# Kernel tuning notes

Hardware: AMD Instinct MI355X
Metric: run time of the kernel (lower is better)

## Reference

```python
import jax, jax.numpy as jnp
from jax import lax
import numpy as np


D_MODEL = 1024
BATCH = 8
SEQ = 8192
DEPTH = 1

N_Q_HEADS = 16
N_KV_HEADS = 4
HEAD_DIM = 64
WINDOW = 128
ATTN_BLOCK = 128
ROPE_THETA = 500000.0
ROPE_DIM = HEAD_DIM // 4
HGRN_HEADS = 8
HGRN_DK = 128
HGRN_DV = 128
HGRN_CHUNK = 64
D_FF = 2816
ATTN_WIDTH = N_Q_HEADS * HEAD_DIM
KV_WIDTH = N_KV_HEADS * HEAD_DIM
HGRN_KWIDTH = HGRN_HEADS * HGRN_DK
HGRN_VWIDTH = HGRN_HEADS * HGRN_DV
IN_WIDTHS = (ATTN_WIDTH, KV_WIDTH, KV_WIDTH, HGRN_KWIDTH, HGRN_KWIDTH, HGRN_VWIDTH, HGRN_VWIDTH, D_MODEL, D_MODEL)
D_IN = sum(IN_WIDTHS)
DEEPNORM_ALPHA = (2 * DEPTH) ** 0.25
DEEPNORM_BETA = (8 * DEPTH) ** -0.25
LN_EPS = 1e-5
RMS_EPS = 1e-6
NEG_INF = -1e30


def layer_norm(x, g, b):
    xf = x.astype(jnp.float32)
    mu = jnp.mean(xf, axis=-1, keepdims=True)
    var = jnp.mean(jnp.square(xf - mu), axis=-1, keepdims=True)
    y = (xf - mu) * lax.rsqrt(var + LN_EPS) * g.astype(jnp.float32) + b.astype(jnp.float32)
    return y.astype(x.dtype)


def swiglu(x, w1, w3, w2):
    return (jax.nn.silu(x @ w1) * (x @ w3)) @ w2


def rope_tables(seq_len):
    pos = jnp.arange(seq_len, dtype=jnp.float32)
    inv_freq = ROPE_THETA ** (-jnp.arange(0, ROPE_DIM, 2, dtype=jnp.float32) / ROPE_DIM)
    ang = pos[:, None] * inv_freq[None, :]
    return jnp.cos(ang)[None, :, None, :], jnp.sin(ang)[None, :, None, :]


def partial_rope(t, cos, sin):
    tf = t.astype(jnp.float32)
    half = ROPE_DIM // 2
    t1, t2, rest = tf[..., :half], tf[..., half:ROPE_DIM], tf[..., ROPE_DIM:]
    rot = jnp.concatenate([t1 * cos - t2 * sin, t2 * cos + t1 * sin, rest], axis=-1)
    return rot.astype(t.dtype)


def sliding_window_attention(q, k, v, sinks):
    B, S = q.shape[0], q.shape[1]
    nb = S // ATTN_BLOCK
    grp = N_Q_HEADS // N_KV_HEADS
    qb = q.reshape(B, nb, ATTN_BLOCK, N_KV_HEADS, grp, HEAD_DIM)

    def band(t):
        tp = jnp.pad(t, ((0, 0), (ATTN_BLOCK, 0), (0, 0), (0, 0)))
        tp = tp.reshape(B, nb + 1, ATTN_BLOCK, N_KV_HEADS, HEAD_DIM)
        return jnp.concatenate([tp[:, :-1], tp[:, 1:]], axis=2)

    kb, vb = band(k), band(v)
    scores = jnp.einsum('bnqkgd,bnskd->bnkgqs', qb, kb).astype(jnp.float32) * (HEAD_DIM ** -0.5)
    qi = jnp.arange(ATTN_BLOCK)[:, None]
    kj = jnp.arange(2 * ATTN_BLOCK)[None, :]
    blk = jnp.arange(nb)[:, None, None]
    dist = qi + ATTN_BLOCK - kj
    mask = (dist >= 0) & (dist < WINDOW) & (blk * ATTN_BLOCK + kj - ATTN_BLOCK >= 0)
    scores = jnp.where(mask[None, :, None, None], scores, NEG_INF)
    sink = sinks.astype(jnp.float32).reshape(1, 1, N_KV_HEADS, grp, 1, 1)
    m = jnp.maximum(jnp.max(scores, axis=-1, keepdims=True), sink)
    p = jnp.exp(scores - m)
    denom = jnp.sum(p, axis=-1, keepdims=True) + jnp.exp(sink - m)
    probs = (p / denom).astype(v.dtype)
    out = jnp.einsum('bnkgqs,bnskd->bnqkgd', probs, vb)
    return out.reshape(B, S, ATTN_WIDTH)


def hgrn2_recurrence(q, f_logit, v, lb):
    B, S = q.shape[0], q.shape[1]
    nc = S // HGRN_CHUNK
    lb = lb.reshape(HGRN_HEADS, HGRN_DK)
    f = lb + (1.0 - lb) * jax.nn.sigmoid(f_logit.astype(jnp.float32))
    k = 1.0 - f

    def chunks(t):
        return t.reshape(B, nc, HGRN_CHUNK, HGRN_HEADS, t.shape[-1]).transpose(0, 3, 1, 2, 4)

    qc, kc, vc = chunks(q.astype(jnp.float32)), chunks(k), chunks(v.astype(jnp.float32))
    gc = jnp.cumsum(chunks(jnp.log(f)), axis=3)
    g_last = gc[:, :, :, -1:, :]
    q_dec = qc * jnp.exp(gc)
    k_inv = kc * jnp.exp(-gc)
    k_end = kc * jnp.exp(g_last - gc)
    causal = jnp.tril(jnp.ones((HGRN_CHUNK, HGRN_CHUNK), dtype=bool))
    scores = jnp.where(causal, jnp.einsum('bhntd,bhnsd->bhnts', q_dec, k_inv), 0.0)
    o_intra = jnp.einsum('bhnts,bhnse->bhnte', scores, vc)
    upd = jnp.einsum('bhnsd,bhnse->bhnde', k_end, vc)
    decay = jnp.exp(g_last[:, :, :, 0, :])

    def step(state, inp):
        a_n, u_n = inp
        return state * a_n[..., None] + u_n, state

    s0 = jnp.zeros((B, HGRN_HEADS, HGRN_DK, HGRN_DV), jnp.float32)
    _, s_start = lax.scan(step, s0, (jnp.moveaxis(decay, 2, 0), jnp.moveaxis(upd, 2, 0)))
    s_start = jnp.moveaxis(s_start, 0, 2)
    o = o_intra + jnp.einsum('bhntd,bhnde->bhnte', q_dec, s_start)
    return o.transpose(0, 2, 3, 1, 4).reshape(B, S, HGRN_HEADS, HGRN_DV)


def token_mixer(h, w_in, b_in, sinks, lb, norm_g, w_pa, w_ph, w_out, cos, sin):
    B, S = h.shape[0], h.shape[1]
    proj = h @ w_in + b_in
    splits = np.cumsum(IN_WIDTHS)[:-1].tolist()
    q_a, k_a, v_a, f_h, q_h, i_h, og_h, gate_a, gate_h = jnp.split(proj, splits, axis=-1)
    q_a = partial_rope(q_a.reshape(B, S, N_Q_HEADS, HEAD_DIM), cos, sin)
    k_a = partial_rope(k_a.reshape(B, S, N_KV_HEADS, HEAD_DIM), cos, sin)
    v_a = v_a.reshape(B, S, N_KV_HEADS, HEAD_DIM)
    y_attn = sliding_window_attention(q_a, k_a, v_a, sinks)
    q_h = jax.nn.silu(q_h).reshape(B, S, HGRN_HEADS, HGRN_DK)
    o_h = hgrn2_recurrence(q_h, f_h.reshape(B, S, HGRN_HEADS, HGRN_DK),
                           i_h.reshape(B, S, HGRN_HEADS, HGRN_DV), lb)
    o_h = o_h * lax.rsqrt(jnp.mean(jnp.square(o_h), axis=-1, keepdims=True) + RMS_EPS) * norm_g.astype(jnp.float32)
    y_hgrn = o_h.reshape(B, S, HGRN_VWIDTH).astype(h.dtype) * jax.nn.silu(og_h)
    merged = jax.nn.sigmoid(gate_a) * (y_attn @ w_pa) + jax.nn.sigmoid(gate_h) * (y_hgrn @ w_ph)
    return merged @ w_out


def setup_inputs(seed: int = 0) -> dict:
    key = jax.random.key(seed)
    ks = jax.random.split(key, 24)

    def nrm(k, shape, scale):
        return jax.random.normal(k, shape, jnp.float32) * scale

    D = D_MODEL
    return {
        'x': nrm(ks[0], (BATCH, SEQ, D), 1.0),
        'ln1_g': 1.0 + nrm(ks[1], (DEPTH, D), 0.02),
        'ln1_b': nrm(ks[2], (DEPTH, D), 0.02),
        'ffn1_w1': nrm(ks[3], (DEPTH, D, D_FF), D ** -0.5),
        'ffn1_w3': nrm(ks[4], (DEPTH, D, D_FF), D ** -0.5),
        'ffn1_w2': nrm(ks[5], (DEPTH, D_FF, D), D_FF ** -0.5 * DEEPNORM_BETA),
        'ln2_g': 1.0 + nrm(ks[6], (DEPTH, D), 0.02),
        'ln2_b': nrm(ks[7], (DEPTH, D), 0.02),
        'w_in': nrm(ks[8], (DEPTH, D, D_IN), D ** -0.5),
        'b_in': nrm(ks[9], (DEPTH, D_IN), 0.02),
        'attn_sinks': nrm(ks[10], (DEPTH, N_Q_HEADS), 0.5),
        'hgrn_lb_logits': nrm(ks[11], (DEPTH + 1, HGRN_KWIDTH), 0.1),
        'hgrn_norm_g': 1.0 + nrm(ks[12], (DEPTH, HGRN_DV), 0.02),
        'w_proj_attn': nrm(ks[13], (DEPTH, ATTN_WIDTH, D), ATTN_WIDTH ** -0.5 * DEEPNORM_BETA),
        'w_proj_hgrn': nrm(ks[14], (DEPTH, HGRN_VWIDTH, D), HGRN_VWIDTH ** -0.5 * DEEPNORM_BETA),
        'w_out': nrm(ks[15], (DEPTH, D, D), D ** -0.5 * DEEPNORM_BETA),
        'ln3_g': 1.0 + nrm(ks[16], (DEPTH, D), 0.02),
        'ln3_b': nrm(ks[17], (DEPTH, D), 0.02),
        'ffn2_w1': nrm(ks[18], (DEPTH, D, D_FF), D ** -0.5),
        'ffn2_w3': nrm(ks[19], (DEPTH, D, D_FF), D ** -0.5),
        'ffn2_w2': nrm(ks[20], (DEPTH, D_FF, D), D_FF ** -0.5 * DEEPNORM_BETA),
    }


def reference(x, ln1_g, ln1_b, ffn1_w1, ffn1_w3, ffn1_w2, ln2_g, ln2_b, w_in, b_in,
              attn_sinks, hgrn_lb_logits, hgrn_norm_g, w_proj_attn, w_proj_hgrn, w_out,
              ln3_g, ln3_b, ffn2_w1, ffn2_w3, ffn2_w2):
    cos, sin = rope_tables(x.shape[1])
    lb_all = jnp.cumsum(jax.nn.softmax(hgrn_lb_logits.astype(jnp.float32), axis=0), axis=0)
    for l in range(DEPTH):
        x = layer_norm(DEEPNORM_ALPHA * x + 0.5 * swiglu(x, ffn1_w1[l], ffn1_w3[l], ffn1_w2[l]),
                       ln1_g[l], ln1_b[l])
        mix = token_mixer(x, w_in[l], b_in[l], attn_sinks[l], lb_all[l], hgrn_norm_g[l],
                          w_proj_attn[l], w_proj_hgrn[l], w_out[l], cos, sin)
        x = layer_norm(DEEPNORM_ALPHA * x + mix, ln2_g[l], ln2_b[l])
        x = layer_norm(DEEPNORM_ALPHA * x + 0.5 * swiglu(x, ffn2_w1[l], ffn2_w3[l], ffn2_w2[l]),
                       ln3_g[l], ln3_b[l])
    return x
```

## Files before the change

### kernel.hip

```cpp
#include <hip/hip_runtime.h>
#include <hip/hip_cooperative_groups.h>
#include <cstdio>
#include <cstdint>
#include <cmath>
namespace cg = cooperative_groups;

#ifndef MK_PER_PHASE
#define MK_PER_PHASE 0
#endif

#define LAS __attribute__((address_space(3)))
typedef unsigned short bf16_t;
typedef short bf16x8 __attribute__((ext_vector_type(8)));
typedef float f32x4 __attribute__((ext_vector_type(4)));
typedef unsigned u32x4 __attribute__((ext_vector_type(4)));
typedef unsigned u32x2 __attribute__((ext_vector_type(2)));

constexpr int D = 1024, BATCH = 8, SEQ = 8192, M = BATCH * SEQ, DFF = 2816, NPJ = 5632, NIN = 7680;
constexpr float ALPHA = 1.189207115002721f;
constexpr float LN_EPS = 1e-5f, RMS_EPS = 1e-6f;
constexpr int PC_Q = 0, PC_I = 1024, PC_F = 2048, PC_QH = 3072, PC_K = 4096, PC_V = 4352, PC_OG = 4608;

constexpr size_t MiB = 1u << 20;
constexpr size_t WS_TAB = 1 * MiB;
constexpr size_t WS_ROPE = WS_TAB, WS_LB = WS_TAB + 512 * 1024, WS_BIAS = WS_LB + 4096;
constexpr size_t WS_W13A = 2 * MiB, WS_W2A = 13 * MiB, WS_WIN = 19 * MiB, WS_WM = 34 * MiB, WS_WOUT = 38 * MiB, WS_W13B = 40 * MiB, WS_W2B = 51 * MiB;
constexpr size_t WS_XB = 64 * MiB;
constexpr size_t WS_PJ = 192 * MiB;
constexpr size_t WS_END = 896 * MiB;

__device__ __forceinline__ unsigned cvt_pk_bf16(float lo, float hi) { unsigned r; asm volatile("v_cvt_pk_bf16_f32 %0, %1, %2" : "=v"(r) : "v"(lo), "v"(hi)); return r; }
__device__ __forceinline__ float bf2f(unsigned short v) { return __uint_as_float((unsigned)v << 16); }
__device__ __forceinline__ float bflo(unsigned v) { return __uint_as_float(v << 16); }
__device__ __forceinline__ float bfhi(unsigned v) { return __uint_as_float(v & 0xffff0000u); }
__device__ __forceinline__ float sigmoidf_(float x) { return __builtin_amdgcn_rcpf(1.0f + __expf(-x)); }
__device__ __forceinline__ float siluf_(float x) { return x * sigmoidf_(x); }

namespace pg8 {
constexpr int BM = 256, BK = 64, HALF = 128, HTB = HALF * BK * 2, STAGE_BYTES = 8 * HTB, NXCD = 8, WGM = 8;
__host__ __device__ __forceinline__ int lds_byte(int r, int c) { const int st = (r >> 4) * 2 + (c >> 5), rr = r & 15, cc = c & 31, ob = rr * 64 + cc * 2; return st * 1024 + (ob ^ (((ob >> 9) & 1) << 5)); }
__host__ __device__ __forceinline__ void stage_rc(int b, int& R, int& C) { const int st = b / 1024, sb = b % 1024, swz = sb ^ (((sb >> 9) & 1) << 5); R = (st >> 1) * 16 + swz / 64; C = (st & 1) * 32 + (swz % 64) / 2; }
__host__ __device__ __forceinline__ int perm32(int rho) { const int n = rho >> 4, i = rho & 15; return 8 * (i >> 2) + 4 * n + (i & 3); }

struct Unit { int pm, pn; };
struct Gemm { const bf16_t* A; const bf16_t* Bt; int lda, ldb, K, M, N; int subA, subB; };

struct StaticOrder {
    int nM, nN, nwg, G, c;
    __host__ __device__ void init(int M_, int N_, int G_, int c_) { nM = M_ / BM; nN = N_ / BM; nwg = nM * nN; G = G_; c = c_; }
    __host__ __device__ bool next(int i, Unit& u) const {
        const long L = (long)i * G + c; if (L >= nwg) return false;
        int wgid = (int)L; { const int q = nwg / NXCD, r = nwg % NXCD, xcd = wgid % NXCD, off = wgid / NXCD; wgid = (xcd < r ? xcd * (q + 1) : r * (q + 1) + (xcd - r) * q) + off; }
        const int nig = WGM * nN, gid = wgid / nig, fm = gid * WGM, gsz = (nM - fm) < WGM ? (nM - fm) : WGM;
        u.pm = fm + ((wgid % nig) % gsz); u.pn = (wgid % nig) / gsz; return true;
    }
};

typedef f32x4 Acc[2][2][4][2];

template <class Epi>
__device__ __forceinline__ void gemm_phase(LAS unsigned char* lds, const Gemm g, const StaticOrder& S, const Epi& E) {
    const int tid = threadIdx.x, wid = __builtin_amdgcn_readfirstlane(tid >> 6), lane = tid & 63, wr = wid >> 2, wc = wid & 3, fr = lane & 15, fq = lane >> 4;
    const int K = g.K, nt = K / BK;
    unsigned voffA[2], voffB[2];
// ... 194 lines not shown
#pragma unroll
                    for (int bj = 0; bj < 2; ++bj) {
                        const bf16_t* gp = P + (size_t)(row0 + ai * HALF + m * 16) * NPJ + PC_F + u.pn * BM + bj * HALF + wc * 32 + 8 * fq;
                        const u32x4 ga = *(const u32x4*)gp, gh = *(const u32x4*)(gp + 1024);
#pragma unroll
                        for (int i = 0; i < 2; ++i) {
                            acc[ai][bj][m][0][2 * i] *= bflo(ga[i]) * __builtin_amdgcn_rcpf(bflo(gh[i])); acc[ai][bj][m][0][2 * i + 1] *= bfhi(ga[i]) * __builtin_amdgcn_rcpf(bfhi(gh[i]));
                            acc[ai][bj][m][1][2 * i] *= bflo(ga[2 + i]) * __builtin_amdgcn_rcpf(bflo(gh[2 + i])); acc[ai][bj][m][1][2 * i + 1] *= bfhi(ga[2 + i]) * __builtin_amdgcn_rcpf(bfhi(gh[2 + i]));
                        }
                    }
                    asm volatile("" ::: "memory");
                }
        } else {
#pragma unroll
            for (int ai = 0; ai < 2; ++ai)
#pragma unroll
                for (int m = 0; m < 4; ++m) {
#pragma unroll
                    for (int bj = 0; bj < 2; ++bj) {
                        const int row = row0 + ai * HALF + m * 16, c = u.pn * BM + bj * HALF + wc * 32 + 8 * fq;
                        const u32x4 gh = *(const u32x4*)(P + (size_t)row * NPJ + PC_QH + c);
                        f32x4 v0 = acc[ai][bj][m][0], v1 = acc[ai][bj][m][1];
#pragma unroll
                        for (int i = 0; i < 2; ++i) { v0[2 * i] *= bflo(gh[i]); v0[2 * i + 1] *= bfhi(gh[i]); v1[2 * i] *= bflo(gh[2 + i]); v1[2 * i + 1] *= bfhi(gh[2 + i]); }
                        *(u32x4*)(O + (size_t)row * D + c) = pack8(v0, v1);
                    }
                    asm volatile("" ::: "memory");
                }
        }
    }
};
}

constexpr int NWAVES = 8, NTHR = 512;
constexpr int LDS_BYTES = 147456;
struct Params { const float* in[21]; float* out; unsigned char* ws; float inv_freq[8]; int ph_lo, ph_hi; };
enum { I_X = 0, I_LN1G, I_LN1B, I_F1W1, I_F1W3, I_F1W2, I_LN2G, I_LN2B, I_WIN, I_BIN, I_SINKS, I_LBL, I_NORMG, I_WPA, I_WPH, I_WOUT, I_LN3G, I_LN3B, I_F2W1, I_F2W3, I_F2W2 };

__device__ __forceinline__ float wave_sum(float v) {
#pragma unroll
    for (int o = 1; o < 64; o <<= 1) v += __shfl_xor(v, o);
    return v;
}
__device__ __forceinline__ int dst_row(int mode, int c) {
    if (mode == 0) return c;
    if (mode == 1) return (c >> 7) * 256 + (c & 127);
    if (mode == 2) return (c >> 7) * 256 + 128 + (c & 127);
    if (c < 1024) return PC_Q + c;
    if (c < 1280) return PC_K + (c - 1024);
    if (c < 1536) return PC_V + (c - 1280);
    if (c < 2560) return PC_F + (c - 1536);
    if (c < 3584) return PC_QH + (c - 2560);
    if (c < 4608) return PC_I + (c - 3584);
    return c;
}
__device__ __forceinline__ void transpose_item(const float* W, int K, int N, bf16_t* WT, int ldt, int kofs, int mode, LAS float* scr, int item, int lane) {
    const int nblk = N / 32, kb = item / nblk, nb = item % nblk, k0 = 64 * kb, n0 = 32 * nb;
#pragma unroll 8
    for (int i = 0; i < 32; ++i) { const int kk = 2 * i + (lane >> 5); scr[kk * 33 + (lane & 31)] = W[(size_t)(k0 + kk) * N + n0 + (lane & 31)]; }
    asm volatile("s_waitcnt lgkmcnt(0)" ::: "memory");
    const int c = lane & 7; const int r0 = dst_row(mode, n0);
#pragma unroll
    for (int j = 0; j < 4; ++j) { const int n = (lane >> 3) + 8 * j; const LAS float* s = scr + (8 * c) * 33 + n;
        u32x4 o; o.x = cvt_pk_bf16(s[0 * 33], s[1 * 33]); o.y = cvt_pk_bf16(s[2 * 33], s[3 * 33]); o.z = cvt_pk_bf16(s[4 * 33], s[5 * 33]); o.w = cvt_pk_bf16(s[6 * 33], s[7 * 33]);
        *(u32x4*)(WT + (size_t)(r0 + n) * ldt + kofs + k0 + 8 * c) = o; }
    asm volatile("s_waitcnt lgkmcnt(0)" ::: "memory");
// ... 3 lines not shown
    f32x4 v[4]; float s = 0.f;
#pragma unroll
    for (int j = 0; j < 4; ++j) { v[j] = xr[64 * j]; s += (v[j][0] + v[j][1]) + (v[j][2] + v[j][3]); }
    const float mean = wave_sum(s) * (1.f / D); float s2 = 0.f;
#pragma unroll
    for (int j = 0; j < 4; ++j) { v[j] = v[j] - mean; s2 += (v[j][0] * v[j][0] + v[j][1] * v[j][1]) + (v[j][2] * v[j][2] + v[j][3] * v[j][3]); }
    const float rstd = 1.f / sqrtf(wave_sum(s2) * (1.f / D) + LN_EPS);
#pragma unroll
    for (int j = 0; j < 4; ++j) {
        const f32x4 gg = ((const f32x4*)g)[lane + 64 * j], bb = ((const f32x4*)bt)[lane + 64 * j];
        const f32x4 o = v[j] * rstd * gg + bb;
        xr[64 * j] = o;
        if (brow) { u32x2 w; w.x = cvt_pk_bf16(o[0], o[1]); w.y = cvt_pk_bf16(o[2], o[3]); ((u32x2*)brow)[lane + 64 * j] = w; }
    }
}

__device__ __forceinline__ void attn_unit(int b, int blk, int kvh, bf16_t* P, const float* sinks, LAS unsigned char* lds) {
    const int tid = threadIdx.x, lane = tid & 63, w = __builtin_amdgcn_readfirstlane(tid >> 6), fr = lane & 15, fq = lane >> 4;
    LAS bf16_t* Ks = (LAS bf16_t*)lds;
    LAS bf16_t* Vt = (LAS bf16_t*)(lds + 36864);
    const size_t row0 = (size_t)b * SEQ + (size_t)blk * 128;
#pragma unroll
    for (int i = 0; i < 4; ++i) {
        const int v = tid + 512 * i, kk = v >> 3, c8 = v & 7;
        u32x4 kx = (u32x4){0u, 0u, 0u, 0u}, vx = kx;
        if (blk > 0 || kk >= 128) { const bf16_t* rp = P + (row0 + kk - 128) * NPJ + kvh * 64 + c8 * 8; kx = *(const u32x4*)(rp + PC_K); vx = *(const u32x4*)(rp + PC_V); }
        *(LAS u32x4*)(Ks + kk * 72 + c8 * 8) = kx;
#pragma unroll
        for (int j = 0; j < 8; ++j) Vt[(c8 * 8 + j) * 260 + kk] = (bf16_t)(vx[j >> 1] >> (16 * (j & 1)));
    }
    __syncthreads();
    const int g = w >> 1, half = w & 1, hq = kvh * 4 + g;
    const float sink = sinks[hq];
    for (int mi = 0; mi < 4; ++mi) {
        const int t0 = 64 * half + 16 * mi;
        const bf16_t* qp = P + (row0 + t0 + fr) * NPJ + PC_Q + hq * 64 + fq * 8;
        const bf16x8 q0 = *(const bf16x8*)qp, q1 = *(const bf16x8*)(qp + 32);
        f32x4 s[12];
#pragma unroll
        for (int kt = 0; kt < 3; ++kt)
#pragma unroll
            for (int nt = 0; nt < 4; ++nt) {
                const int kk0 = 64 * (half + kt) + 16 * nt;
                const bf16x8 a0 = *(const LAS bf16x8*)(Ks + (kk0 + fr) * 72 + fq * 8), a1 = *(const LAS bf16x8*)(Ks + (kk0 + fr) * 72 + 32 + fq * 8);
                f32x4 a = (f32x4){0.f, 0.f, 0.f, 0.f};
                a = __builtin_amdgcn_mfma_f32_16x16x32_bf16(a0, q0, a, 0, 0, 0);
                a = __builtin_amdgcn_mfma_f32_16x16x32_bf16(a1, q1, a, 0, 0, 0);
                s[kt * 4 + nt] = a;
            }
        const int t = t0 + fr;
        float mx = -1e30f;
#pragma unroll
        for (int kt = 0; kt < 3; ++kt)
#pragma unroll
            for (int nt = 0; nt < 4; ++nt)
#pragma unroll
                for (int j = 0; j < 4; ++j) {
                    const int kk = 64 * (half + kt) + 16 * nt + 4 * fq + j, dist = t + 128 - kk;
                    const bool ok = dist >= 0 && dist < 128 && (blk > 0 || kk >= 128);
                    const float sv = ok ? s[kt * 4 + nt][j] : -1e30f; s[kt * 4 + nt][j] = sv; mx = fmaxf(mx, sv);
                }
        mx = fmaxf(mx, __shfl_xor(mx, 16)); mx = fmaxf(mx, __shfl_xor(mx, 32)); mx = fmaxf(mx, sink);
        float sum = 0.f;
#pragma unroll
        for (int i = 0; i < 12; ++i)
#pragma unroll
            for (int j = 0; j < 4; ++j) { const float p = __expf(s[i][j] - mx); s[i][j] = p; sum += p; }
        sum += __shfl_xor(sum, 16); sum += __shfl_xor(sum, 32);
        const float inv = 1.0f / (sum + __expf(sink - mx));
        f32x4 O[4];
#pragma unroll
        for (int dt = 0; dt < 4; ++dt) O[dt] = (f32x4){0.f, 0.f, 0.f, 0.f};
#pragma unroll
        for (int kt = 0; kt < 3; ++kt)
#pragma unroll
            for (int np = 0; np < 2; ++np) {
                const f32x4 pa = s[kt * 4 + 2 * np], pb = s[kt * 4 + 2 * np + 1];
                const u32x4 pw = pg8::pack8(pa, pb);
                const bf16x8 pf = __builtin_bit_cast(bf16x8, pw);
                const int kb = 64 * (half + kt) + 32 * np;
#pragma unroll
                for (int dt = 0; dt < 4; ++dt) {
                    const LAS bf16_t* vp = Vt + (16 * dt + fr) * 260 + kb + 4 * fq;
                    const u32x2 lo = *(const LAS u32x2*)vp, hi = *(const LAS u32x2*)(vp + 16);
                    const u32x4 vw = (u32x4){lo.x, lo.y, hi.x, hi.y};
                    O[dt] = __builtin_amdgcn_mfma_f32_16x16x32_bf16(pf, __builtin_bit_cast(bf16x8, vw), O[dt], 0, 0, 0);
                }
            }
#pragma unroll
        for (int j = 0; j < 4; ++j) {
            const float iq = __shfl(inv, 4 * fq + j);
            bf16_t* op = P + (row0 + t0 + 4 * fq + j) * NPJ + PC_Q + hq * 64 + fr;
#pragma unroll
            for (int dt = 0; dt < 4; ++dt) op[16 * dt] = (bf16_t)(cvt_pk_bf16(O[dt][j] * iq, 0.f) & 0xffffu);
        }
    }
    __syncthreads();
}

__device__ __forceinline__ void hgrn_unit(int b, int h, bf16_t* P, const float* norm_g, LAS unsigned char* lds) {
    const int tid = threadIdx.x, lane = tid & 63, w = __builtin_amdgcn_readfirstlane(tid >> 6), fr = lane & 15, fq = lane >> 4;
    const int tq = tid >> 7, d = tid & 127;
    LAS bf16_t* QD = (LAS bf16_t*)(lds);
    LAS bf16_t* KI = (LAS bf16_t*)(lds + 17408);
    LAS bf16_t* KET = (LAS bf16_t*)(lds + 34816);
    LAS bf16_t* VT = (LAS bf16_t*)(lds + 53248);
    LAS bf16_t* SC = (LAS bf16_t*)(lds + 71680);
    LAS bf16_t* ST = (LAS bf16_t*)(lds + 80896);
    LAS float* SEG = (LAS float*)(lds + 115712);
    LAS float* DEC = (LAS float*)(lds + 117760);
    LAS float* SS = (LAS float*)(lds + 118272);
    for (int i = tid; i < 34816 / 4; i += NTHR) ((LAS unsigned*)ST)[i] = 0u;
    f32x4 S[8];
#pragma unroll
    for (int i = 0; i < 8; ++i) S[i] = (f32x4){0.f, 0.f, 0.f, 0.f};
    const size_t rowbase = (size_t)b * SEQ;
    const bf16_t* pin = P + (rowbase + 16 * tq) * NPJ + h * 128 + d;
    unsigned short qv[16], gv[16], vv[16];
#pragma unroll
    for (int i = 0; i < 16; ++i) { const bf16_t* r = pin + (size_t)i * NPJ; vv[i] = r[PC_I]; gv[i] = r[PC_F]; qv[i] = r[PC_QH]; }
    const int ti = w & 3, eh = w >> 2;
    float ng[4];
#pragma unroll
    for (int et = 0; et < 4; ++et) ng[et] = norm_g[16 * (4 * eh + et) + fr];
    for (int c = 0; c < 128; ++c) {
        float run = 0.f;
#pragma unroll
        for (int i = 0; i < 16; ++i) run += bf2f(gv[i]);
        SEG[tq * 128 + d] = run;
        __syncthreads();
        const float s0 = SEG[d], s1 = SEG[128 + d], s2 = SEG[256 + d], s3 = SEG[384 + d];
        const float glast = (s0 + s1) + (s2 + s3);
        float gc = tq == 0 ? 0.f : tq == 1 ? s0 : tq == 2 ? s0 + s1 : (s0 + s1) + s2;
        const float decay = __expf(glast);
        if (tq == 0) DEC[d] = decay;
        unsigned kew[8], vw[8];
#pragma unroll
        for (int i = 0; i < 16; i += 2) {
            float ke2[2];
#pragma unroll
            for (int z = 0; z < 2; ++z) {
                const float gg = bf2f(gv[i + z]); gc += gg;
                const float eg = __expf(gc), einv = __builtin_amdgcn_rcpf(eg), kk = 1.0f - __expf(gg), ki = kk * einv;
                const int t = 16 * tq + i + z;
                QD[t * 136 + d] = (bf16_t)(cvt_pk_bf16(bf2f(qv[i + z]) * eg, 0.f) & 0xffffu);
                KI[t * 136 + d] = (bf16_t)(cvt_pk_bf16(ki, 0.f) & 0xffffu);
                ke2[z] = ki * decay;
            }
            kew[i >> 1] = cvt_pk_bf16(ke2[0], ke2[1]);
            vw[i >> 1] = (unsigned)vv[i] | ((unsigned)vv[i + 1] << 16);
        }
        *(LAS u32x4*)(KET + d * 72 + 16 * tq) = (u32x4){kew[0], kew[1], kew[2], kew[3]};
        *(LAS u32x4*)(KET + d * 72 + 16 * tq + 8) = (u32x4){kew[4], kew[5], kew[6], kew[7]};
        *(LAS u32x4*)(VT + d * 72 + 16 * tq) = (u32x4){vw[0], vw[1], vw[2], vw[3]};
        *(LAS u32x4*)(VT + d * 72 + 16 * tq + 8) = (u32x4){vw[4], vw[5], vw[6], vw[7]};
        if (c + 1 < 128) {
            const bf16_t* pn = pin + (size_t)(c + 1) * 64 * NPJ;
#pragma unroll
            for (int i = 0; i < 16; ++i) { const bf16_t* r = pn + (size_t)i * NPJ; vv[i] = r[PC_I]; gv[i] = r[PC_F]; qv[i] = r[PC_QH]; }
        }
        __syncthreads();
        {
            const int si = w & 3;
#pragma unroll
            for (int z = 0; z < 2; ++z) {
                const int tj = 2 * (w >> 2) + z;
                f32x4 a = (f32x4){0.f, 0.f, 0.f, 0.f};
                if (si <= tj) {
#pragma unroll
                    for (int ks = 0; ks < 4; ++ks) {
                        const bf16x8 ka = *(const LAS bf16x8*)(KI + (16 * si + fr) * 136 + ks * 32 + fq * 8);
                        const bf16x8 qb = *(const LAS bf16x8*)(QD + (16 * tj + fr) * 136 + ks * 32 + fq * 8);
                        a = __builtin_amdgcn_mfma_f32_16x16x32_bf16(ka, qb, a, 0, 0, 0);
                    }
                    const int tt = 16 * tj + fr;
#pragma unroll
                    for (int j = 0; j < 4; ++j) if (16 * si + 4 * fq + j > tt) a[j] = 0.f;
                }
                u32x2 o; o.x = cvt_pk_bf16(a[0], a[1]); o.y = cvt_pk_bf16(a[2], a[3]);
                *(LAS u32x2*)(SC + (16 * tj + fr) * 72 + 16 * si + 4 * fq) = o;
            }
        }
        unsigned short ogv[4][4];
        bf16_t* orow = P + (rowbase + (size_t)c * 64 + 16 * ti + 4 * fq) * NPJ + h * 128 + 64 * eh + fr;
#pragma unroll
        for (int j = 0; j < 4; ++j)
#pragma unroll
            for (int et = 0; et < 4; ++et) ogv[j][et] = orow[(size_t)j * NPJ + PC_OG + 16 * et];
        __syncthreads();
        f32x4 o[4];
#pragma unroll
        for (int et = 0; et < 4; ++et) {
            f32x4 a = (f32x4){0.f, 0.f, 0.f, 0.f};
            const int e = 16 * (4 * eh + et) + fr;
#pragma unroll
            for (int ks = 0; ks < 2; ++ks) {
                const bf16x8 sa = *(const LAS bf16x8*)(SC + (16 * ti + fr) * 72 + ks * 32 + fq * 8);
                const bf16x8 vb = *(const LAS bf16x8*)(VT + e * 72 + ks * 32 + fq * 8);
                a = __builtin_amdgcn_mfma_f32_16x16x32_bf16(sa, vb, a, 0, 0, 0);
            }
#pragma unroll
            for (int ks = 0; ks < 4; ++ks) {
                const bf16x8 qa = *(const LAS bf16x8*)(QD + (16 * ti + fr) * 136 + ks * 32 + fq * 8);
                const bf16x8 sb = *(const LAS bf16x8*)(ST + e * 136 + ks * 32 + fq * 8);
                a = __builtin_amdgcn_mfma_f32_16x16x32_bf16(qa, sb, a, 0, 0, 0);
            }
            o[et] = a;
        }
#pragma unroll
        for (int j = 0; j < 4; ++j) {
            float q = (o[0][j] * o[0][j] + o[1][j] * o[1][j]) + (o[2][j] * o[2][j] + o[3][j] * o[3][j]);
            q += __shfl_xor(q, 1); q += __shfl_xor(q, 2); q += __shfl_xor(q, 4); q += __shfl_xor(q, 8);
            if (fr == 0) SS[(16 * ti + 4 * fq + j) * 2 + eh] = q;
        }
        {
            float dc[4];
#pragma unroll
            for (int j = 0; j < 4; ++j) dc[j] = DEC[16 * w + 4 * fq + j];
            const bf16x8 ka0 = *(const LAS bf16x8*)(KET + (16 * w + fr) * 72 + fq * 8), ka1 = *(const LAS bf16x8*)(KET + (16 * w + fr) * 72 + 32 + fq * 8);
#pragma unroll
            for (int et = 0; et < 8; ++et) {
                f32x4 a = S[et];
#pragma unroll
                for (int j = 0; j < 4; ++j) a[j] *= dc[j];
                const bf16x8 vb0 = *(const LAS bf16x8*)(VT + (16 * et + fr) * 72 + fq * 8), vb1 = *(const LAS bf16x8*)(VT + (16 * et + fr) * 72 + 32 + fq * 8);
                a = __builtin_amdgcn_mfma_f32_16x16x32_bf16(ka0, vb0, a, 0, 0, 0);
                a = __builtin_amdgcn_mfma_f32_16x16x32_bf16(ka1, vb1, a, 0, 0, 0);
                S[et] = a;
            }
        }
        __syncthreads();
#pragma unroll
        for (int et = 0; et < 8; ++et) { u32x2 sw; sw.x = cvt_pk_bf16(S[et][0], S[et][1]); sw.y = cvt_pk_bf16(S[et][2], S[et][3]);
            *(LAS u32x2*)(ST + (16 * et + fr) * 136 + 16 * w + 4 * fq) = sw; }
#pragma unroll
        for (int j = 0; j < 4; ++j) {
            const int t = 16 * ti + 4 * fq + j;
            const float r = __builtin_amdgcn_rsqf((SS[t * 2] + SS[t * 2 + 1]) * (1.0f / 128.0f) + RMS_EPS);
#pragma unroll
            for (int et = 0; et < 4; ++et) orow[(size_t)j * NPJ + PC_I + 16 * et] = (bf16_t)(cvt_pk_bf16(o[et][j] * r * ng[et] * bf2f(ogv[j][et]), 0.f) & 0xffffu);
        }
    }
    __syncthreads();
}

__global__ void __launch_bounds__(NTHR, 2) mk_fwd(Params p) {
    extern __shared__ __attribute__((aligned(16))) unsigned char lds_raw[];
    LAS unsigned char* lds = (LAS unsigned char*)lds_raw;
    const int tid = threadIdx.x, lane = tid & 63, wave = __builtin_amdgcn_readfirstlane(tid >> 6);
    const int G = gridDim.x, bx = blockIdx.x;
    const int gw = bx * NWAVES + wave, NGW = G * NWAVES;
    unsigned char* ws = p.ws;
    bf16_t* W13A = (bf16_t*)(ws + WS_W13A); bf16_t* W2A = (bf16_t*)(ws + WS_W2A); bf16_t* WIN = (bf16_t*)(ws + WS_WIN); bf16_t* WM = (bf16_t*)(ws + WS_WM);
    bf16_t* WOUT = (bf16_t*)(ws + WS_WOUT); bf16_t* W13B = (bf16_t*)(ws + WS_W13B); bf16_t* W2B = (bf16_t*)(ws + WS_W2B);
    bf16_t* XB = (bf16_t*)(ws + WS_XB); bf16_t* PJ = (bf16_t*)(ws + WS_PJ); bf16_t* HB = PJ;
    float* ROPE = (float*)(ws + WS_ROPE); float* LB = (float*)(ws + WS_LB); float* BIAS = (float*)(ws + WS_BIAS);
    float* out = p.out;
    const int lo = p.ph_lo, hi = p.ph_hi;
#ifndef PH_MASK
#define PH_MASK 0x1fff
#endif
#define IN(k) (((PH_MASK >> (k)) & 1) && lo <= (k) && (k) < hi)
#if MK_PER_PHASE
#define SEAM(k) do { } while (0)
#else
#define SEAM(k) do { if (IN(k) && IN((k) + 1)) { __threadfence(); cg::this_grid().sync(); } } while (0)
#endif

    if (IN(0)) {
        LAS float* scr = (LAS float*)(lds + wave * 16384);
        constexpr int IT_F = (D / 64) * (DFF / 32), IT_F2 = (DFF / 64) * (D / 32), IT_IN = (D / 64) * (NIN / 32), IT_SQ = (D / 64) * (D / 32);
        constexpr int NITEMS = 4 * IT_F + 2 * IT_F2 + IT_IN + 3 * IT_SQ;
        for (int it = gw; it < NITEMS; it += NGW) {
            int r = it;
            if (r < IT_F) { transpose_item(p.in[I_F1W1], D, DFF, W13A, D, 0, 1, scr, r, lane); continue; } r -= IT_F;
            if (r < IT_F) { transpose_item(p.in[I_F1W3], D, DFF, W13A, D, 0, 2, scr, r, lane); continue; } r -= IT_F;
            if (r < IT_F) { transpose_item(p.in[I_F2W1], D, DFF, W13B, D, 0, 1, scr, r, lane); continue; } r -= IT_F;
            if (r < IT_F) { transpose_item(p.in[I_F2W3], D, DFF, W13B, D, 0, 2, scr, r, lane); continue; } r -= IT_F;
            if (r < IT_F2) { transpose_item(p.in[I_F1W2], DFF, D, W2A, DFF, 0, 0, scr, r, lane); continue; } r -= IT_F2;
            if (r < IT_F2) { transpose_item(p.in[I_F2W2], DFF, D, W2B, DFF, 0, 0, scr, r, lane); continue; } r -= IT_F2;
            if (r < IT_IN) { transpose_item(p.in[I_WIN], D, NIN, WIN, D, 0, 3, scr, r, lane); continue; } r -= IT_IN;
            if (r < IT_SQ) { transpose_item(p.in[I_WPA], D, D, WM, 2 * D, 0, 0, scr, r, lane); continue; } r -= IT_SQ;
            if (r < IT_SQ) { transpose_item(p.in[I_WPH], D, D, WM, 2 * D, D, 0, scr, r, lane); continue; } r -= IT_SQ;
            transpose_item(p.in[I_WOUT], D, D, WOUT, D, 0, 0, scr, r, lane);
        }
        const int gt = bx * NTHR + tid, NGT = G * NTHR;
        for (int i = gt; i < M * D / 8; i += NGT) {
            const f32x4 a = ((const f32x4*)p.in[I_X])[2 * (size_t)i], b = ((const f32x4*)p.in[I_X])[2 * (size_t)i + 1];
            ((u32x4*)XB)[i] = pg8::pack8(a, b);
        }
        for (int i = gt; i < SEQ * 8; i += NGT) {
            const int pos = i >> 3, f = i & 7;
            const float ang = (float)pos * p.inv_freq[f];
            const double rev = (double)ang * 0.15915494309189535; const float fr_ = (float)(rev - rint(rev));
            ROPE[pos * 16 + f] = __builtin_amdgcn_cosf(fr_); ROPE[pos * 16 + 8 + f] = __builtin_amdgcn_sinf(fr_);
        }
        for (int i = gt; i < 1024; i += NGT) { const float l0 = p.in[I_LBL][i], l1 = p.in[I_LBL][1024 + i]; LB[i] = 1.0f / (1.0f + expf(l1 - l0)); }
        for (int i = gt; i < NIN; i += NGT) BIAS[dst_row(3, i)] = p.in[I_BIN][i];
    }
    SEAM(0);
    if (IN(1)) {
        pg8::Gemm g{XB, W13A, D, D, D, M, 2 * DFF, 0, 0}; pg8::StaticOrder S; S.init(M, 2 * DFF, G, bx);
        pg8::EpiSwiglu E{HB};
        pg8::gemm_phase(lds, g, S, E);
    }
    SEAM(1);
    if (IN(2)) {
        pg8::Gemm g{HB, W2A, DFF, DFF, DFF, M, D, 0, 0}; pg8::StaticOrder S; S.init(M, D, G, bx);
        pg8::EpiResid E{p.in[I_X], out, ALPHA, 0.5f};
        pg8::gemm_phase(lds, g, S, E);
    }
    SEAM(2);
    if (IN(3)) { for (int m = gw; m < M; m += NGW) ln_row(out + (size_t)m * D, XB + (size_t)m * D, p.in[I_LN1G], p.in[I_LN1B], lane); }
    SEAM(3);
    if (IN(4)) {
        pg8::Gemm g{XB, WIN, D, D, D, M, NPJ, 0, 0}; pg8::StaticOrder S; S.init(M, NPJ, G, bx);
        pg8::EpiProj E{PJ, BIAS, LB, ROPE};
        pg8::gemm_phase(lds, g, S, E);
    }
    SEAM(4);
    if (IN(5)) {
        const int NH = 64;
        if (G > NH) {
            if (bx < NH) hgrn_unit(bx >> 3, bx & 7, PJ, p.in[I_NORMG], lds);
            else for (int u = bx - NH; u < BATCH * 64 * 4; u += G - NH) attn_unit(u >> 8, (u >> 2) & 63, u & 3, PJ, p.in[I_SINKS], lds);
        } else {
            for (int u = bx; u < NH; u += G) hgrn_unit(u >> 3, u & 7, PJ, p.in[I_NORMG], lds);
            for (int u = bx; u < BATCH * 64 * 4; u += G) attn_unit(u >> 8, (u >> 2) & 63, u & 3, PJ, p.in[I_SINKS], lds);
        }
    }
    SEAM(5);
    if (IN(6)) {
        pg8::Gemm g{XB, WIN + (size_t)NPJ * D, D, D, D, M, 2 * D, 0, 0}; pg8::StaticOrder S; S.init(M, 2 * D, G, bx);
        pg8::EpiGate E{PJ, BIAS};
        pg8::gemm_phase(lds, g, S, E);
    }
    SEAM(6);
    if (IN(7)) {
        pg8::Gemm g{PJ, WM, NPJ, 2 * D, D, M, D, D * 2, D * 2}; pg8::StaticOrder S; S.init(M, D, G, bx);
        pg8::EpiMerge E{PJ, XB};
        pg8::gemm_phase(lds, g, S, E);
    }
    SEAM(7);
    if (IN(8)) {
        pg8::Gemm g{XB, WOUT, D, D, D, M, D, 0, 0}; pg8::StaticOrder S; S.init(M, D, G, bx);
        pg8::EpiResid E{out, out, ALPHA, 1.0f};
        pg8::gemm_phase(lds, g, S, E);
    }
    SEAM(8);
    if (IN(9)) { for (int m = gw; m < M; m += NGW) ln_row(out + (size_t)m * D, XB + (size_t)m * D, p.in[I_LN2G], p.in[I_LN2B], lane); }
    SEAM(9);
    if (IN(10)) {
        pg8::Gemm g{XB, W13B, D, D, D, M, 2 * DFF, 0, 0}; pg8::StaticOrder S; S.init(M, 2 * DFF, G, bx);
        pg8::EpiSwiglu E{HB};
        pg8::gemm_phase(lds, g, S, E);
    }
    SEAM(10);
    if (IN(11)) {
        pg8::Gemm g{HB, W2B, DFF, DFF, DFF, M, D, 0, 0}; pg8::StaticOrder S; S.init(M, D, G, bx);
        pg8::EpiResid E{out, out, ALPHA, 0.5f};
        pg8::gemm_phase(lds, g, S, E);
    }
    SEAM(11);
    if (IN(12)) { for (int m = gw; m < M; m += NGW) ln_row(out + (size_t)m * D, nullptr, p.in[I_LN3G], p.in[I_LN3B], lane); }
#undef IN
#undef SEAM
}

constexpr int N_PHASES = 13;

extern "C" void kernel_launch(void* const* d_in, const int* in_sizes, int n_in, void* d_out, int out_size, void* d_ws, size_t ws_size, hipStream_t stream) {
    static int grid = 0;
    if (grid == 0) {
        if (n_in != 21 || in_sizes[0] != M * D || out_size != M * D || ws_size < WS_END) {
            fprintf(stderr, "kernel_launch: unexpected shapes/workspace: n_in %d in0 %d out %d ws %zu (need %zu)\n", n_in, n_in > 0 ? in_sizes[0] : -1, out_size, ws_size, (size_t)WS_END);
            grid = -1; return; }
        int dev = 0, cus = 0, per_cu = 0;
        (void)hipGetDevice(&dev); (void)hipDeviceGetAttribute(&cus, hipDeviceAttributeMultiprocessorCount, dev);
        if (hipFuncSetAttribute((const void*)mk_fwd, hipFuncAttributeMaxDynamicSharedMemorySize, LDS_BYTES) != hipSuccess) { fprintf(stderr, "kernel_launch: hipFuncSetAttribute failed\n"); grid = -1; return; }
        if (hipOccupancyMaxActiveBlocksPerMultiprocessor(&per_cu, (const void*)mk_fwd, NTHR, LDS_BYTES) != hipSuccess || per_cu < 1) { fprintf(stderr, "kernel_launch: occupancy query says %d\n", per_cu); per_cu = 1; }
        (void)hipGetLastError();
        grid = cus * 1;
        if (grid <= 0) grid = 256;
    }
    if (grid < 0) return;
    Params p{};
    for (int i = 0; i < 21; ++i) p.in[i] = (const float*)d_in[i];
    p.out = (float*)d_out; p.ws = (unsigned char*)d_ws;
    for (int i = 0; i < 8; ++i) p.inv_freq[i] = powf(500000.0f, -(float)(2 * i) / 16.0f);
#if MK_PER_PHASE
    for (int ph = 0; ph < N_PHASES; ++ph) { p.ph_lo = ph; p.ph_hi = ph + 1; hipLaunchKernelGGL(mk_fwd, dim3(grid), dim3(NTHR), LDS_BYTES, stream, p); }
#else
    p.ph_lo = 0; p.ph_hi = N_PHASES;
    void* args[] = {&p};
    hipError_t e = hipLaunchCooperativeKernel((const void*)mk_fwd, dim3(grid), dim3(NTHR), args, LDS_BYTES, stream);
    if (e != hipSuccess) fprintf(stderr, "kernel_launch: cooperative launch failed: %s (grid %d)\n", hipGetErrorString(e), grid);
#endif
}
```

Measured before the change: 5.792 ms.

## Split HGRN recurrence into parallel segments and add hierarchical XCD grid barrier

The serial 128-chunk HGRN scan per (batch, head) is split into four 32-chunk segments. A lite pass computes each segment's end state and cumulative decay, and a second phase seeds each segment from the earlier ones, so 256 blocks do the recurrence instead of 64. Cooperative grid syncs after phase 0 are replaced by a custom two-level per-XCD atomic barrier with a timeout, backed by a workspace region zeroed by a memset each launch. The change also adds sched_barrier hints and no-unroll in attention and a builtin bf16 conversion, at the cost of an extra phase, extra workspace traffic and a riskier hand-written barrier.

```diff
diff --git a/kernel.hip b/kernel.hip
--- a/kernel.hip
+++ b/kernel.hip
@@ -27,9 +27,12 @@
 constexpr size_t WS_W13A = 2 * MiB, WS_W2A = 13 * MiB, WS_WIN = 19 * MiB, WS_WM = 34 * MiB, WS_WOUT = 38 * MiB, WS_W13B = 40 * MiB, WS_W2B = 51 * MiB;
 constexpr size_t WS_XB = 64 * MiB;
 constexpr size_t WS_PJ = 192 * MiB;
-constexpr size_t WS_END = 896 * MiB;
-
-__device__ __forceinline__ unsigned cvt_pk_bf16(float lo, float hi) { unsigned r; asm volatile("v_cvt_pk_bf16_f32 %0, %1, %2" : "=v"(r) : "v"(lo), "v"(hi)); return r; }
+constexpr size_t WS_U = 896 * MiB;
+constexpr size_t WS_DSEG = 912 * MiB;
+constexpr size_t WS_END = 913 * MiB;
+
+typedef float f32x2_t __attribute__((ext_vector_type(2))); typedef __bf16 bf16x2_t __attribute__((ext_vector_type(2)));
+__device__ __forceinline__ unsigned cvt_pk_bf16(float lo, float hi) { f32x2_t v = {lo, hi}; bf16x2_t b = __builtin_convertvector(v, bf16x2_t); return __builtin_bit_cast(unsigned, b); }
 __device__ __forceinline__ float bf2f(unsigned short v) { return __uint_as_float((unsigned)v << 16); }
 __device__ __forceinline__ float bflo(unsigned v) { return __uint_as_float(v << 16); }
 __device__ __forceinline__ float bfhi(unsigned v) { return __uint_as_float(v & 0xffff0000u); }
@@ -290,6 +293,75 @@
 };
 }
 
+#define RLX_AGENT __ATOMIC_RELAXED, __HIP_MEMORY_SCOPE_AGENT
+#define XB_TMO      128
+#define XB_XCNT(j)  (256  + 64 * (j))
+#define XB_XSUB(j)  (1280 + 64 * (j))
+#define XB_XGEN(j)  (2304 + 64 * (j))
+#define XB_TOP      3328
+#define XB_TOPGEN   3392
+#define XCD_BAR_WORDS 3456
+#define XB_SPIN_CAP (1u << 18)
+
+__device__ __forceinline__ unsigned xb_ld(unsigned* p)              { return __hip_atomic_load(p, __ATOMIC_RELAXED, __HIP_MEMORY_SCOPE_AGENT); }
+__device__ __forceinline__ unsigned xb_add(unsigned* p, unsigned v) { return __hip_atomic_fetch_add(p, v, __ATOMIC_RELAXED, __HIP_MEMORY_SCOPE_AGENT); }
+__device__ __forceinline__ unsigned xb_xcc_id() { return (unsigned)__builtin_amdgcn_s_getreg((3 << 11) | 20) & 0xFu; }
+#define XB_SPIN(cond, bar) do { unsigned _sp = 0; while (cond) { __builtin_amdgcn_s_sleep(1); \
+    if ((++_sp & 255u) == 0u) { if (xb_ld(&(bar)[XB_TMO])) break; if (_sp > XB_SPIN_CAP) { atomicAdd(&(bar)[XB_TMO], 1u); break; } } } } while (0)
+
+struct XcdBarrier {
+    unsigned* bar; unsigned x;
+    volatile LAS unsigned* st;
+};
+
+__device__ __forceinline__ XcdBarrier xcd_barrier_post(unsigned* bar, volatile LAS unsigned* st) {
+    XcdBarrier b; b.bar = bar; b.x = xb_xcc_id(); b.st = st;
+    if (threadIdx.x == 0) (void)xb_add(&bar[XB_XCNT(b.x)], 1u);
+    return b;
+}
+__device__ __forceinline__ void xcd_barrier_complete(unsigned* bar, unsigned x, unsigned& nloc, unsigned& nx) {
+    const unsigned G = gridDim.x * gridDim.y * gridDim.z;
+    unsigned sum, cnt, mine, sp = 0u;
+    for (;;) {
+        sum = 0u; cnt = 0u; mine = 0u;
+#pragma unroll
+        for (unsigned j = 0; j < 16; ++j) { const unsigned c = xb_ld(&bar[XB_XCNT(j)]); sum += c; cnt += (c > 0u) ? 1u : 0u; mine = (j == x) ? c : mine; }
+        if (sum == G) break;
+        __builtin_amdgcn_s_sleep(1);
+        if ((++sp & 255u) == 0u) { if (xb_ld(&bar[XB_TMO])) break; if (sp > XB_SPIN_CAP) { atomicAdd(&bar[XB_TMO], 1u); break; } }
+    }
+    nloc = mine > 0u ? mine : 1u; nx = cnt > 0u ? cnt : 1u;
+}
+
+__device__ __forceinline__ void xcd_barrier(const XcdBarrier& b) {
+    asm volatile("s_waitcnt vmcnt(0)" ::: "memory");
+    __syncthreads();
+    if (threadIdx.x == 0) {
+        unsigned* bar = b.bar;
+        __builtin_amdgcn_s_waitcnt(0);
+        unsigned nloc = b.st[0], nx = b.st[1];
+        if (nloc == 0u) { xcd_barrier_complete(bar, b.x, nloc, nx); b.st[0] = nloc; b.st[1] = nx; }
+        const unsigned old = xb_add(&bar[XB_XSUB(b.x)], 1u);
+        const unsigned gen = old / nloc;
+        if (old + 1u == (gen + 1u) * nloc) {
+            __builtin_amdgcn_fence(__ATOMIC_RELEASE, "agent");
+            asm volatile("s_waitcnt vmcnt(0)" ::: "memory");
+            const unsigned og = xb_add(&bar[XB_TOP], 1u);
+            const unsigned tg = og / nx;
+            if (og + 1u == (tg + 1u) * nx) xb_add(&bar[XB_TOPGEN], 1u);
+            else XB_SPIN(xb_ld(&bar[XB_TOPGEN]) == tg, bar);
+            __builtin_amdgcn_fence(__ATOMIC_ACQUIRE, "agent");
+            xb_add(&bar[XB_XGEN(b.x)], 1u);
+            asm volatile("s_waitcnt vmcnt(0)" ::: "memory");
+        } else {
+            XB_SPIN(xb_ld(&bar[XB_XGEN(b.x)]) == gen, bar);
+            __builtin_amdgcn_fence(__ATOMIC_ACQUIRE, "agent");
+            asm volatile("s_waitcnt vmcnt(0)" ::: "memory");
+        }
+    }
+    __syncthreads();
+}
+
 constexpr int NWAVES = 8, NTHR = 512;
 constexpr int LDS_BYTES = 147456;
 struct Params { const float* in[21]; float* out; unsigned char* ws; float inv_freq[8]; int ph_lo, ph_hi; };
@@ -359,6 +431,7 @@
     __syncthreads();
     const int g = w >> 1, half = w & 1, hq = kvh * 4 + g;
     const float sink = sinks[hq];
+#pragma unroll 1
     for (int mi = 0; mi < 4; ++mi) {
         const int t0 = 64 * half + 16 * mi;
         const bf16_t* qp = P + (row0 + t0 + fr) * NPJ + PC_Q + hq * 64 + fq * 8;
@@ -374,6 +447,7 @@
                 a = __builtin_amdgcn_mfma_f32_16x16x32_bf16(a0, q0, a, 0, 0, 0);
                 a = __builtin_amdgcn_mfma_f32_16x16x32_bf16(a1, q1, a, 0, 0, 0);
                 s[kt * 4 + nt] = a;
+                if (nt == 3) __builtin_amdgcn_sched_barrier(0);
             }
         const int t = t0 + fr;
         float mx = -1e30f;
@@ -395,6 +469,7 @@
             for (int j = 0; j < 4; ++j) { const float p = __expf(s[i][j] - mx); s[i][j] = p; sum += p; }
         sum += __shfl_xor(sum, 16); sum += __shfl_xor(sum, 32);
         const float inv = 1.0f / (sum + __expf(sink - mx));
+        __builtin_amdgcn_sched_barrier(0);
         f32x4 O[4];
 #pragma unroll
         for (int dt = 0; dt < 4; ++dt) O[dt] = (f32x4){0.f, 0.f, 0.f, 0.f};
@@ -413,6 +488,7 @@
                     const u32x4 vw = (u32x4){lo.x, lo.y, hi.x, hi.y};
                     O[dt] = __builtin_amdgcn_mfma_f32_16x16x32_bf16(pf, __builtin_bit_cast(bf16x8, vw), O[dt], 0, 0, 0);
                 }
+                __builtin_amdgcn_sched_barrier(0);
             }
 #pragma unroll
         for (int j = 0; j < 4; ++j) {
@@ -425,7 +501,8 @@
     __syncthreads();
 }
 
-__device__ __forceinline__ void hgrn_unit(int b, int h, bf16_t* P, const float* norm_g, LAS unsigned char* lds) {
+template <bool LITE>
+__device__ __forceinline__ void hgrn_unit(int b, int h, int seg, bf16_t* P, const float* norm_g, float* Ubuf, float* Dbuf, LAS unsigned char* lds) {
     const int tid = threadIdx.x, lane = tid & 63, w = __builtin_amdgcn_readfirstlane(tid >> 6), fr = lane & 15, fq = lane >> 4;
     const int tq = tid >> 7, d = tid & 127;
     LAS bf16_t* QD = (LAS bf16_t*)(lds);
@@ -437,20 +514,34 @@
     LAS float* SEG = (LAS float*)(lds + 115712);
     LAS float* DEC = (LAS float*)(lds + 117760);
     LAS float* SS = (LAS float*)(lds + 118272);
-    for (int i = tid; i < 34816 / 4; i += NTHR) ((LAS unsigned*)ST)[i] = 0u;
+    const int bh = b * 8 + h;
     f32x4 S[8];
 #pragma unroll
     for (int i = 0; i < 8; ++i) S[i] = (f32x4){0.f, 0.f, 0.f, 0.f};
+    if constexpr (!LITE) {
+        for (int j = 0; j < seg; ++j) {
+            const int uj = bh * 4 + j;
+            const f32x4 dj = *(const f32x4*)(Dbuf + (size_t)uj * 128 + 16 * w + 4 * fq);
+            const f32x4* up = (const f32x4*)Ubuf + ((size_t)uj * 8 + w) * 512 + lane;
+#pragma unroll
+            for (int et = 0; et < 8; ++et) S[et] = S[et] * dj + up[et * 64];
+        }
+#pragma unroll
+        for (int et = 0; et < 8; ++et) { u32x2 sw; sw.x = cvt_pk_bf16(S[et][0], S[et][1]); sw.y = cvt_pk_bf16(S[et][2], S[et][3]);
+            *(LAS u32x2*)(ST + (16 * et + fr) * 136 + 16 * w + 4 * fq) = sw; }
+    }
     const size_t rowbase = (size_t)b * SEQ;
-    const bf16_t* pin = P + (rowbase + 16 * tq) * NPJ + h * 128 + d;
+    const int c0 = 32 * seg, c1 = c0 + 32;
+    const bf16_t* pin = P + (rowbase + (size_t)c0 * 64 + 16 * tq) * NPJ + h * 128 + d;
     unsigned short qv[16], gv[16], vv[16];
 #pragma unroll
-    for (int i = 0; i < 16; ++i) { const bf16_t* r = pin + (size_t)i * NPJ; vv[i] = r[PC_I]; gv[i] = r[PC_F]; qv[i] = r[PC_QH]; }
+    for (int i = 0; i < 16; ++i) { const bf16_t* r = pin + (size_t)i * NPJ; vv[i] = r[PC_I]; gv[i] = r[PC_F]; if constexpr (!LITE) qv[i] = r[PC_QH]; else qv[i] = 0; }
     const int ti = w & 3, eh = w >> 2;
     float ng[4];
 #pragma unroll
-    for (int et = 0; et < 4; ++et) ng[et] = norm_g[16 * (4 * eh + et) + fr];
-    for (int c = 0; c < 128; ++c) {
+    for (int et = 0; et < 4; ++et) ng[et] = LITE ? 0.f : norm_g[16 * (4 * eh + et) + fr];
+    float dprod = 1.0f;
+    for (int c = c0; c < c1; ++c) {
         float run = 0.f;
 #pragma unroll
         for (int i = 0; i < 16; ++i) run += bf2f(gv[i]);
@@ -461,6 +552,7 @@
         float gc = tq == 0 ? 0.f : tq == 1 ? s0 : tq == 2 ? s0 + s1 : (s0 + s1) + s2;
         const float decay = __expf(glast);
         if (tq == 0) DEC[d] = decay;
+        dprod *= decay;
         unsigned kew[8], vw[8];
 #pragma unroll
         for (int i = 0; i < 16; i += 2) {
@@ -468,11 +560,15 @@
 #pragma unroll
             for (int z = 0; z < 2; ++z) {
                 const float gg = bf2f(gv[i + z]); gc += gg;
-                const float eg = __expf(gc), einv = __builtin_amdgcn_rcpf(eg), kk = 1.0f - __expf(gg), ki = kk * einv;
-                const int t = 16 * tq + i + z;
-                QD[t * 136 + d] = (bf16_t)(cvt_pk_bf16(bf2f(qv[i + z]) * eg, 0.f) & 0xffffu);
-                KI[t * 136 + d] = (bf16_t)(cvt_pk_bf16(ki, 0.f) & 0xffffu);
-                ke2[z] = ki * decay;
+                if constexpr (LITE) {
+                    ke2[z] = (1.0f - __expf(gg)) * __expf(glast - gc);
+                } else {
+                    const float eg = __expf(gc), einv = __builtin_amdgcn_rcpf(eg), kk = 1.0f - __expf(gg), ki = kk * einv;
+                    const int t = 16 * tq + i + z;
+                    QD[t * 136 + d] = (bf16_t)(cvt_pk_bf16(bf2f(qv[i + z]) * eg, 0.f) & 0xffffu);
+                    KI[t * 136 + d] = (bf16_t)(cvt_pk_bf16(ki, 0.f) & 0xffffu);
+                    ke2[z] = ki * decay;
+                }
             }
             kew[i >> 1] = cvt_pk_bf16(ke2[0], ke2[1]);
             vw[i >> 1] = (unsigned)vv[i] | ((unsigned)vv[i + 1] << 16);
@@ -481,12 +577,16 @@
         *(LAS u32x4*)(KET + d * 72 + 16 * tq + 8) = (u32x4){kew[4], kew[5], kew[6], kew[7]};
         *(LAS u32x4*)(VT + d * 72 + 16 * tq) = (u32x4){vw[0], vw[1], vw[2], vw[3]};
         *(LAS u32x4*)(VT + d * 72 + 16 * tq + 8) = (u32x4){vw[4], vw[5], vw[6], vw[7]};
-        if (c + 1 < 128) {
-            const bf16_t* pn = pin + (size_t)(c + 1) * 64 * NPJ;
-#pragma unroll
-            for (int i = 0; i < 16; ++i) { const bf16_t* r = pn + (size_t)i * NPJ; vv[i] = r[PC_I]; gv[i] = r[PC_F]; qv[i] = r[PC_QH]; }
+        if (c + 1 < c1) {
+            const bf16_t* pn = pin + (size_t)(c + 1 - c0) * 64 * NPJ;
+#pragma unroll
+            for (int i = 0; i < 16; ++i) { const bf16_t* r = pn + (size_t)i * NPJ; vv[i] = r[PC_I]; gv[i] = r[PC_F]; if constexpr (!LITE) qv[i] = r[PC_QH]; }
         }
         __syncthreads();
+        f32x4 o[4];
+        unsigned short ogv[4][4];
+        bf16_t* orow = P + (rowbase + (size_t)c * 64 + 16 * ti + 4 * fq) * NPJ + h * 128 + 64 * eh + fr;
+        if constexpr (!LITE) {
         {
             const int si = w & 3;
 #pragma unroll
@@ -504,18 +604,15 @@
 #pragma unroll
                     for (int j = 0; j < 4; ++j) if (16 * si + 4 * fq + j > tt) a[j] = 0.f;
                 }
-                u32x2 o; o.x = cvt_pk_bf16(a[0], a[1]); o.y = cvt_pk_bf16(a[2], a[3]);
-                *(LAS u32x2*)(SC + (16 * tj + fr) * 72 + 16 * si + 4 * fq) = o;
+                u32x2 ow; ow.x = cvt_pk_bf16(a[0], a[1]); ow.y = cvt_pk_bf16(a[2], a[3]);
+                *(LAS u32x2*)(SC + (16 * tj + fr) * 72 + 16 * si + 4 * fq) = ow;
             }
         }
-        unsigned short ogv[4][4];
-        bf16_t* orow = P + (rowbase + (size_t)c * 64 + 16 * ti + 4 * fq) * NPJ + h * 128 + 64 * eh + fr;
 #pragma unroll
         for (int j = 0; j < 4; ++j)
 #pragma unroll
             for (int et = 0; et < 4; ++et) ogv[j][et] = orow[(size_t)j * NPJ + PC_OG + 16 * et];
         __syncthreads();
-        f32x4 o[4];
 #pragma unroll
         for (int et = 0; et < 4; ++et) {
             f32x4 a = (f32x4){0.f, 0.f, 0.f, 0.f};
@@ -540,6 +637,7 @@
             q += __shfl_xor(q, 1); q += __shfl_xor(q, 2); q += __shfl_xor(q, 4); q += __shfl_xor(q, 8);
             if (fr == 0) SS[(16 * ti + 4 * fq + j) * 2 + eh] = q;
         }
+        }
         {
             float dc[4];
 #pragma unroll
@@ -556,6 +654,7 @@
                 S[et] = a;
             }
         }
+        if constexpr (!LITE) {
         __syncthreads();
 #pragma unroll
         for (int et = 0; et < 8; ++et) { u32x2 sw; sw.x = cvt_pk_bf16(S[et][0], S[et][1]); sw.y = cvt_pk_bf16(S[et][2], S[et][3]);
@@ -567,6 +666,14 @@
 #pragma unroll
             for (int et = 0; et < 4; ++et) orow[(size_t)j * NPJ + PC_I + 16 * et] = (bf16_t)(cvt_pk_bf16(o[et][j] * r * ng[et] * bf2f(ogv[j][et]), 0.f) & 0xffffu);
         }
+        }
+    }
+    if constexpr (LITE) {
+        const int uu = bh * 4 + seg;
+        f32x4* up = (f32x4*)Ubuf + ((size_t)uu * 8 + w) * 512 + lane;
+#pragma unroll
+        for (int et = 0; et < 8; ++et) up[et * 64] = S[et];
+        if (tq == 0) Dbuf[(size_t)uu * 128 + d] = dprod;
     }
     __syncthreads();
 }
@@ -584,14 +691,20 @@
     float* ROPE = (float*)(ws + WS_ROPE); float* LB = (float*)(ws + WS_LB); float* BIAS = (float*)(ws + WS_BIAS);
     float* out = p.out;
     const int lo = p.ph_lo, hi = p.ph_hi;
+    volatile LAS unsigned* MISC = (volatile LAS unsigned*)(lds + 131072 + 320);
+    if (tid < 32) MISC[tid] = 0u;
+    __syncthreads();
+#if !MK_PER_PHASE
+    XcdBarrier bar = xcd_barrier_post((unsigned*)ws, MISC + 8);
+#endif
 #ifndef PH_MASK
-#define PH_MASK 0x1fff
+#define PH_MASK 0x3fff
 #endif
 #define IN(k) (((PH_MASK >> (k)) & 1) && lo <= (k) && (k) < hi)
 #if MK_PER_PHASE
 #define SEAM(k) do { } while (0)
 #else
-#define SEAM(k) do { if (IN(k) && IN((k) + 1)) { __threadfence(); cg::this_grid().sync(); } } while (0)
+#define SEAM(k) do { if (IN(k) && IN((k) + 1)) { if ((k) == 0) cg::this_grid().sync(); else xcd_barrier(bar); } } while (0)
 #endif
 
     if (IN(0)) {
@@ -646,55 +759,60 @@
         pg8::gemm_phase(lds, g, S, E);
     }
     SEAM(4);
+    float* UB = (float*)(ws + WS_U); float* DB = (float*)(ws + WS_DSEG);
     if (IN(5)) {
-        const int NH = 64;
-        if (G > NH) {
-            if (bx < NH) hgrn_unit(bx >> 3, bx & 7, PJ, p.in[I_NORMG], lds);
-            else for (int u = bx - NH; u < BATCH * 64 * 4; u += G - NH) attn_unit(u >> 8, (u >> 2) & 63, u & 3, PJ, p.in[I_SINKS], lds);
+        if (G == 256) {
+            const int seg = bx & 3, bh = bx >> 2;
+            int u0, nu;
+            if (seg < 3) { u0 = (bh * 3 + seg) * 5; nu = 5; } else { u0 = 960 + bh * 17; nu = 17; }
+            if (seg < 3) hgrn_unit<true>(bh >> 3, bh & 7, seg, PJ, p.in[I_NORMG], UB, DB, lds);
+            for (int u = u0; u < u0 + nu; ++u) attn_unit(u >> 8, (u >> 2) & 63, u & 3, PJ, p.in[I_SINKS], lds);
         } else {
-            for (int u = bx; u < NH; u += G) hgrn_unit(u >> 3, u & 7, PJ, p.in[I_NORMG], lds);
+            for (int u = bx; u < 256; u += G) if ((u & 3) < 3) hgrn_unit<true>(u >> 5, (u >> 2) & 7, u & 3, PJ, p.in[I_NORMG], UB, DB, lds);
             for (int u = bx; u < BATCH * 64 * 4; u += G) attn_unit(u >> 8, (u >> 2) & 63, u & 3, PJ, p.in[I_SINKS], lds);
         }
     }
     SEAM(5);
-    if (IN(6)) {
+    if (IN(6)) { for (int u = bx; u < 256; u += G) hgrn_unit<false>(u >> 5, (u >> 2) & 7, u & 3, PJ, p.in[I_NORMG], UB, DB, lds); }
+    SEAM(6);
+    if (IN(7)) {
         pg8::Gemm g{XB, WIN + (size_t)NPJ * D, D, D, D, M, 2 * D, 0, 0}; pg8::StaticOrder S; S.init(M, 2 * D, G, bx);
         pg8::EpiGate E{PJ, BIAS};
         pg8::gemm_phase(lds, g, S, E);
     }
-    SEAM(6);
-    if (IN(7)) {
+    SEAM(7);
+    if (IN(8)) {
         pg8::Gemm g{PJ, WM, NPJ, 2 * D, D, M, D, D * 2, D * 2}; pg8::StaticOrder S; S.init(M, D, G, bx);
         pg8::EpiMerge E{PJ, XB};
         pg8::gemm_phase(lds, g, S, E);
     }
-    SEAM(7);
-    if (IN(8)) {
+    SEAM(8);
+    if (IN(9)) {
         pg8::Gemm g{XB, WOUT, D, D, D, M, D, 0, 0}; pg8::StaticOrder S; S.init(M, D, G, bx);
         pg8::EpiResid E{out, out, ALPHA, 1.0f};
         pg8::gemm_phase(lds, g, S, E);
     }
-    SEAM(8);
-    if (IN(9)) { for (int m = gw; m < M; m += NGW) ln_row(out + (size_t)m * D, XB + (size_t)m * D, p.in[I_LN2G], p.in[I_LN2B], lane); }
     SEAM(9);
-    if (IN(10)) {
+    if (IN(10)) { for (int m = gw; m < M; m += NGW) ln_row(out + (size_t)m * D, XB + (size_t)m * D, p.in[I_LN2G], p.in[I_LN2B], lane); }
+    SEAM(10);
+    if (IN(11)) {
         pg8::Gemm g{XB, W13B, D, D, D, M, 2 * DFF, 0, 0}; pg8::StaticOrder S; S.init(M, 2 * DFF, G, bx);
         pg8::EpiSwiglu E{HB};
         pg8::gemm_phase(lds, g, S, E);
     }
-    SEAM(10);
-    if (IN(11)) {
+    SEAM(11);
+    if (IN(12)) {
         pg8::Gemm g{HB, W2B, DFF, DFF, DFF, M, D, 0, 0}; pg8::StaticOrder S; S.init(M, D, G, bx);
         pg8::EpiResid E{out, out, ALPHA, 0.5f};
         pg8::gemm_phase(lds, g, S, E);
     }
-    SEAM(11);
-    if (IN(12)) { for (int m = gw; m < M; m += NGW) ln_row(out + (size_t)m * D, nullptr, p.in[I_LN3G], p.in[I_LN3B], lane); }
+    SEAM(12);
+    if (IN(13)) { for (int m = gw; m < M; m += NGW) ln_row(out + (size_t)m * D, nullptr, p.in[I_LN3G], p.in[I_LN3B], lane); }
 #undef IN
 #undef SEAM
 }
 
-constexpr int N_PHASES = 13;
+constexpr int N_PHASES = 14;
 
 extern "C" void kernel_launch(void* const* d_in, const int* in_sizes, int n_in, void* d_out, int out_size, void* d_ws, size_t ws_size, hipStream_t stream) {
     static int grid = 0;
@@ -711,6 +829,7 @@
         if (grid <= 0) grid = 256;
     }
     if (grid < 0) return;
+    (void)hipMemsetAsync(d_ws, 0, 65536, stream);
     Params p{};
     for (int i = 0; i < 21; ++i) p.in[i] = (const float*)d_in[i];
     p.out = (float*)d_out; p.ws = (unsigned char*)d_ws;
```

After: 4.688 ms. 1.24x faster.
